# Performance work log

Measured on AMD Instinct MI355X. Metric: run time of the kernel, lower is better.

The kernel has to match this reference:

```python
import jax, jax.numpy as jnp
from jax import lax
import numpy as np

D_MODEL = 1024
BATCH = 8
SEQ = 4096
DEPTH = 4

HEAD_DIM = 64
N_HEADS_GROUP = 4
GROUP_WIDTH = N_HEADS_GROUP * HEAD_DIM
N_MIXERS = 4
D_MIX = N_MIXERS * GROUP_WIDTH
D_PLE = 256

RWKV_DECAY_RANK = 32
RWKV_ICL_RANK = 32
RWKV_GATE_RANK = 64
RWKV_GN_EPS = 64e-5
RWKV_WIDTHS = (GROUP_WIDTH, GROUP_WIDTH, GROUP_WIDTH, RWKV_DECAY_RANK, RWKV_ICL_RANK, RWKV_GATE_RANK)
D_IN_A = 3 * GROUP_WIDTH + RWKV_DECAY_RANK + RWKV_ICL_RANK + RWKV_GATE_RANK

GLA_KEY_DIM = 32
GLA_QK_WIDTH = N_HEADS_GROUP * GLA_KEY_DIM
GLA_GATE_RANK = 16
GLA_TAU = 16.0
GLA_CHUNK = 64
GLA_WIDTHS = (GLA_QK_WIDTH, GLA_QK_WIDTH, GROUP_WIDTH, GLA_GATE_RANK, GROUP_WIDTH)
D_IN_B = 2 * GLA_QK_WIDTH + 2 * GROUP_WIDTH + GLA_GATE_RANK

MLSTM_CONV = 4
MLSTM_CHUNK = 64
MLSTM_WIDTHS = (GROUP_WIDTH, GROUP_WIDTH, GROUP_WIDTH, GROUP_WIDTH, N_HEADS_GROUP, N_HEADS_GROUP)
D_IN_C = 4 * GROUP_WIDTH + 2 * N_HEADS_GROUP

MLA_Q_RANK = 256
MLA_KV_RANK = 128
MLA_NOPE = 64
MLA_ROPE = 32
MLA_V = HEAD_DIM
MLA_WIDTHS = (MLA_Q_RANK, MLA_KV_RANK, MLA_ROPE)
D_IN_D = MLA_Q_RANK + MLA_KV_RANK + MLA_ROPE
ROPE_THETA = 10000.0
ATTN_BLOCK = 128

D_IN = D_IN_A + D_IN_B + D_IN_C + D_IN_D

N_EXPERT_GROUPS = 4
EXPERTS_PER_GROUP = 8
N_EXPERTS = N_EXPERT_GROUPS * EXPERTS_PER_GROUP
TOP_K = 2
D_EXPERT = 512
MOE_BLOCK = 256

DN_ALPHA = (2.0 * DEPTH) ** 0.25
DN_BETA = (8.0 * DEPTH) ** -0.25
LN_EPS = 1e-5
NORM_EPS = 1e-6


def split_last(t, widths):
    return jnp.split(t, np.cumsum(widths)[:-1].tolist(), axis=-1)


def heads(t, d):
    return t.reshape(t.shape[:-1] + (t.shape[-1] // d, d))


def layer_norm(x, g, b, eps):
    xf = x.astype(jnp.float32)
    xc = xf - jnp.mean(xf, axis=-1, keepdims=True)
    y = xc * lax.rsqrt(jnp.mean(xc * xc, axis=-1, keepdims=True) + eps) * g
    if b is not None:
        y = y + b
    return y.astype(x.dtype)


def rms_norm(x, g, eps):
    xf = x.astype(jnp.float32)
    return (xf * lax.rsqrt(jnp.mean(xf * xf, axis=-1, keepdims=True) + eps) * g).astype(x.dtype)


def token_shift(x):
    return jnp.pad(x, ((0, 0), (1, 0), (0, 0)))[:, :-1]


def causal_depthwise_conv(x, w, b):
    width, ch = w.shape
    y = lax.conv_general_dilated(x, w[:, None, :].astype(x.dtype), window_strides=(1,),
                                 padding=((width - 1, 0),), dimension_numbers=('NWC', 'WIO', 'NWC'),
                                 feature_group_count=ch)
    return y + b


def rope_cos_sin(positions):
    inv_freq = ROPE_THETA ** (-jnp.arange(0, MLA_ROPE, 2, dtype=jnp.float32) / MLA_ROPE)
    ang = positions.astype(jnp.float32)[..., None] * inv_freq
    return jnp.cos(ang), jnp.sin(ang)


def apply_rope(x, cos, sin):
    x1, x2 = jnp.split(x, 2, axis=-1)
    return jnp.concatenate([x1 * cos - x2 * sin, x1 * sin + x2 * cos], axis=-1).astype(x.dtype)


def rwkv7_scan(r, w, k, v, a, b):
    bsz, _, nh, n = r.shape

    def step(state, inp):
        r_t, w_t, k_t, v_t, a_t, b_t = inp
        sa = jnp.einsum('bhvk,bhk->bhv', state, a_t)
        state = state * w_t[:, :, None, :] + sa[..., None] * b_t[:, :, None, :] + v_t[..., None] * k_t[:, :, None, :]
        return state, jnp.einsum('bhvk,bhk->bhv', state, r_t)

    seq = tuple(jnp.moveaxis(t, 1, 0) for t in (r, w, k, v, a, b))
    _, y = lax.scan(step, jnp.zeros((bsz, nh, n, n), jnp.float32), seq)
    return jnp.moveaxis(y, 0, 1)


def rwkv7_group(u, mu, w0, w_up, a0, a_up, g_up, k_k, k_a, r_k, gn_g, gn_b):
    bsz, s, _ = u.shape
    u = u + (token_shift(u) - u) * mu
    r, k, v, wd, ad, gd = split_last(u, RWKV_WIDTHS)
    log_neg_logw = -jax.nn.softplus(-(w0 + jnp.tanh(wd) @ w_up)) - 0.5
    decay = jnp.exp(-jnp.exp(log_neg_logw.astype(jnp.float32)))
    a = jax.nn.sigmoid(a0 + ad @ a_up)
    g = jax.nn.sigmoid(gd) @ g_up
    kk = heads(k * k_k, HEAD_DIM).astype(jnp.float32)
    kk = kk / jnp.maximum(jnp.sqrt(jnp.sum(kk * kk, axis=-1, keepdims=True)), 1e-12)
    k = k * (1.0 + (a - 1.0) * k_a)
    rh, kh, vh, ah = (heads(t, HEAD_DIM).astype(jnp.float32) for t in (r, k, v, a))
    y = rwkv7_scan(rh, heads(decay, HEAD_DIM), kh, vh, -kk, kk * ah)
    y = layer_norm(y, gn_g.reshape(N_HEADS_GROUP, HEAD_DIM), gn_b.reshape(N_HEADS_GROUP, HEAD_DIM), RWKV_GN_EPS)
    y = y + jnp.sum(rh * kh * r_k, axis=-1, keepdims=True) * vh
    return (y.reshape(bsz, s, GROUP_WIDTH) * g).astype(u.dtype)


def gla_chunked(q, k, v, log_a):
    bsz, s, nh, dk = q.shape
    dv = v.shape[-1]
    n = s // GLA_CHUNK

    def chunks(t):
        return jnp.moveaxis(t.astype(jnp.float32).reshape(bsz, n, GLA_CHUNK, nh, t.shape[-1]), 1, 0)

    causal = jnp.tril(jnp.ones((GLA_CHUNK, GLA_CHUNK), dtype=bool))[None, :, :, None, None]

    def step(state, inp):
        qc, kc, vc, lac = inp
        b = jnp.cumsum(lac, axis=1)
        rel = jnp.exp(jnp.where(causal, b[:, :, None] - b[:, None, :], -jnp.inf))
        scores = jnp.einsum('bihd,bjhd,bijhd->bhij', qc, kc, rel)
        o = jnp.einsum('bhij,bjhv->bihv', scores, vc) + jnp.einsum('bihd,bhdv->bihv', qc * jnp.exp(b), state)
        b_end = b[:, -1]
        state = state * jnp.exp(b_end)[..., None] + jnp.einsum('bjhd,bjhv->bhdv', kc * jnp.exp(b_end[:, None] - b), vc)
        return state, o

    _, o = lax.scan(step, jnp.zeros((bsz, nh, dk, dv), jnp.float32), (chunks(q), chunks(k), chunks(v), chunks(log_a)))
    return jnp.moveaxis(o, 0, 1).reshape(bsz, s, nh, dv)


def gla_group(u, alpha_up, alpha_b, norm_g):
    bsz, s, _ = u.shape
    q, k, v, ad, gate = split_last(u, GLA_WIDTHS)
    log_a = jax.nn.log_sigmoid((ad @ alpha_up + alpha_b).astype(jnp.float32)) / GLA_TAU
    o = gla_chunked(heads(q, GLA_KEY_DIM) * GLA_KEY_DIM ** -0.5, heads(k, GLA_KEY_DIM),
                    heads(v, HEAD_DIM), heads(log_a, GLA_KEY_DIM))
    o = rms_norm(o, norm_g.reshape(N_HEADS_GROUP, HEAD_DIM), NORM_EPS)
    return (o.reshape(bsz, s, GROUP_WIDTH) * jax.nn.silu(gate)).astype(u.dtype)


def mlstm_chunked(q, k, v, log_i, log_f):
    bsz, s, nh, d = q.shape
    c = MLSTM_CHUNK
    n = s // c

    def chunks(t):
        return jnp.moveaxis(t.reshape((bsz, n, c) + t.shape[2:]), 1, 0)

    causal = jnp.tril(jnp.ones((c, c), dtype=bool))

    def step(carry, inp):
        mem, nrm, m = carry
        qc, kc, vc, li, lf = inp
        li = jnp.swapaxes(li, 1, 2)
        f_cum = jnp.cumsum(jnp.swapaxes(lf, 1, 2), axis=-1)
        log_w = jnp.where(causal, f_cum[..., :, None] - f_cum[..., None, :] + li[..., None, :], -jnp.inf)
        log_carry = f_cum + m[..., None]
        m_row = jnp.maximum(jnp.max(log_w, axis=-1), log_carry)
        sc = jnp.einsum('bihd,bjhd->bhij', qc, kc) * jnp.exp(log_w - m_row[..., None])
        w_c = jnp.exp(log_carry - m_row)
        num = jnp.einsum('bhij,bjhd->bhid', sc, vc) + w_c[..., None] * jnp.einsum('bihd,bhde->bhie', qc, mem)
        den = jnp.sum(sc, axis=-1) + w_c * jnp.einsum('bihd,bhd->bhi', qc, nrm)
        h = num / jnp.maximum(jnp.abs(den), jnp.exp(-m_row))[..., None]
        f_end = f_cum[..., -1]
        log_kv = f_end[..., None] - f_cum + li
        m_new = jnp.maximum(f_end + m, jnp.max(log_kv, axis=-1))
        kw = jnp.exp(log_kv - m_new[..., None])
        carry_decay = jnp.exp(f_end + m - m_new)
        mem = carry_decay[..., None, None] * mem + jnp.einsum('bhj,bjhd,bjhe->bhde', kw, kc, vc)
        nrm = carry_decay[..., None] * nrm + jnp.einsum('bhj,bjhd->bhd', kw, kc)
        return (mem, nrm, m_new), jnp.swapaxes(h, 1, 2)

    init = (jnp.zeros((bsz, nh, d, d), jnp.float32), jnp.zeros((bsz, nh, d), jnp.float32),
            jnp.zeros((bsz, nh), jnp.float32))
    _, h = lax.scan(step, init, tuple(chunks(t) for t in (q, k, v, log_i, log_f)))
    return jnp.moveaxis(h, 0, 1).reshape(bsz, s, nh, d)


def mlstm_group(u, conv_w, conv_b, i_b, f_b, norm_g):
    bsz, s, _ = u.shape
    q, k, v, o, ig, fg = split_last(u, MLSTM_WIDTHS)
    qk = jax.nn.silu(causal_depthwise_conv(jnp.concatenate([q, k], axis=-1), conv_w, conv_b))
    q, k = jnp.split(qk, 2, axis=-1)
    log_i = (ig + i_b).astype(jnp.float32)
    log_f = jax.nn.log_sigmoid((fg + f_b).astype(jnp.float32))
    h = mlstm_chunked(heads(q, HEAD_DIM).astype(jnp.float32),
                      heads(k, HEAD_DIM).astype(jnp.float32) * HEAD_DIM ** -0.5,
                      heads(v, HEAD_DIM).astype(jnp.float32), log_i, log_f)
    h = layer_norm(h, norm_g.reshape(N_HEADS_GROUP, HEAD_DIM), None, LN_EPS)
    return (h.reshape(bsz, s, GROUP_WIDTH) * jax.nn.sigmoid(o)).astype(u.dtype)


def mla_group(u, cos, sin, q_norm_g, w_uq, kv_norm_g, w_ukv):
    bsz, s, _ = u.shape
    cq, ckv, kr = split_last(u, MLA_WIDTHS)
    q = heads(rms_norm(cq, q_norm_g, NORM_EPS) @ w_uq, MLA_NOPE + MLA_ROPE)
    kv = heads(rms_norm(ckv, kv_norm_g, NORM_EPS) @ w_ukv, MLA_NOPE + MLA_V)
    q_nope, q_rope = jnp.split(q, [MLA_NOPE], axis=-1)
    k_nope, v = jnp.split(kv, [MLA_NOPE], axis=-1)
# ... rest of the reference not shown
```

## Files before the change

### kernel.hip

```cpp
#ifndef CPU_TEST
#include <hip/hip_runtime.h>
#include <cstdio>
#include <cstdint>
#define HD __device__ __forceinline__
#define HDM __device__ __forceinline__
#define LANES 64
#else
#include <cmath>
#include <cstdio>
#include <cstdint>
#include <cstring>
#include <algorithm>
#define HD static inline
#define HDM inline
#define LANES 1
#endif

#define ONE_LAUNCH 1
#ifndef CFG_SMALL
constexpr int BATCH = 8, SEQ = 4096, DM = 1024, DEPTH = 4, DPLE = 256, DEXP = 512;
#else
constexpr int BATCH = 2, SEQ = 256, DM = 128, DEPTH = 2, DPLE = 32, DEXP = 128;
#endif
constexpr int T = BATCH * SEQ;
// ... 60 lines not shown
constexpr size_t WS_QK = WS_DEN + al256((size_t)T * 4 * 4);
constexpr size_t WS_GA = WS_QK + al256((size_t)T * 512 * 4);
constexpr size_t WS_LG = WS_GA + al256((size_t)T * 128 * 4);
constexpr size_t WS_AQ = WS_LG + al256((size_t)T * 8 * 4);
constexpr size_t WS_AK = WS_AQ + al256((size_t)T * 384 * 2);
constexpr size_t WS_AV = WS_AK + al256((size_t)T * 384 * 2);
constexpr size_t WS_RW_GG = WS_AV + al256((size_t)T * 256 * 2);
constexpr size_t WS_RW_VS = WS_RW_GG + al256((size_t)T * 256 * 2);
constexpr size_t WS_RW_BON = WS_RW_VS + al256((size_t)T * 256 * 2);
constexpr size_t WS_GLA_BLOB = WS_QK;
constexpr size_t WS_ML_BLOB = WS_RW_A;
constexpr size_t WS_MIXER_END = WS_RW_BON + al256((size_t)T * 4 * 4);
constexpr size_t WS_XG = WS_SCR;
constexpr size_t WS_H = WS_XG + al256((size_t)MAXROWS * DM * 2);
constexpr size_t WS_YBUF = WS_H + al256((size_t)MAXROWS * DEXP * 2);
constexpr size_t WS_PP = WS_YBUF + al256((size_t)2 * T * DM * 2);
constexpr size_t WS_TOKINFO = WS_PP + al256((size_t)T * DM * 2);
constexpr size_t WS_LIST = WS_TOKINFO + al256((size_t)T * 16);
constexpr size_t WS_ROWINFO = WS_LIST + al256((size_t)NEXP * T * 4);
constexpr size_t WS_ROWGATE = WS_ROWINFO + al256((size_t)MAXROWS * 4);
constexpr size_t WS_MOE_END = WS_ROWGATE + al256((size_t)MAXROWS * 4);
constexpr size_t WS_END = WS_MIXER_END > WS_MOE_END ? WS_MIXER_END : WS_MOE_END;
constexpr int CW_BAR = 4096;
constexpr int CW_ATT = 8192;
constexpr int CW_CNT = 16384;

struct Ctx {
    const void* in[N_IN];
    float* out;
    unsigned char* ws;
};
#ifndef CPU_TEST
typedef const __attribute__((address_space(4))) Ctx& CtxRef;
#else
typedef const Ctx& CtxRef;
#endif
#define INF(i) ((const float*)C.in[i])
#define WSP(T_, off) ((T_*)(C.ws + (off)))

#ifndef CPU_TEST
HD float dpp_f(float v, int sel) { const int x = __builtin_bit_cast(int, v); int y;
    if (sel == 0) y = __builtin_amdgcn_update_dpp(0, x, 0xB1, 0xF, 0xF, true);
    else if (sel == 1) y = __builtin_amdgcn_update_dpp(0, x, 0x4E, 0xF, 0xF, true);
    else if (sel == 2) y = __builtin_amdgcn_update_dpp(0, x, 0x141, 0xF, 0xF, true);
    else y = __builtin_amdgcn_update_dpp(0, x, 0x140, 0xF, 0xF, true);
    return __builtin_bit_cast(float, y); }
// ... 28 lines not shown
HD float softplusf_(float x) { return x > 15.f ? x : __logf(1.f + __expf(x)); }
#else
HD float softplusf_(float x) { return x > 20.f ? x : (x < -20.f ? expf(x) : log1pf(expf(x))); }
#endif
HD float siluf_(float x) { return x * sigmoidf_(x); }

HD int rowmap(int mode, int n) { return mode == 0 ? n : (mode == 1 ? (n >> 7) * 256 + (n & 127) : (n >> 7) * 256 + 128 + (n & 127)); }
HD void transpose_item(const float* W, int K, int N, int ldw, bf16_t* WT, int ldk, int mode, int item, int lane, wsh_t scr) {
    const int nblk = (N + 31) / 32, kb = item / nblk, nb = item % nblk, k0 = 64 * kb, n0 = 32 * nb;
    for (int idx = lane; idx < 2048; idx += LANES) { const int kk = idx >> 5, nn = idx & 31; const int n = n0 + nn;
        scr[kk * 33 + nn] = (n < N) ? W[(size_t)(k0 + kk) * ldw + n] : 0.f; }
    WSYNC();
    for (int idx = lane; idx < 256; idx += LANES) { const int n = idx >> 3, c = idx & 7;
        unsigned o[4];
        for (int j = 0; j < 4; ++j) o[j] = pk2(scr[(8 * c + 2 * j) * 33 + n], scr[(8 * c + 2 * j + 1) * 33 + n]);
        unsigned* dst = (unsigned*)(WT + (size_t)rowmap(mode, n0 + n) * ldk + k0 + 8 * c);
        dst[0] = o[0]; dst[1] = o[1]; dst[2] = o[2]; dst[3] = o[3]; }
    WSYNC();
}
HD void stage_convert(CtxRef C, int l, int gw, int ngw, int lane, wsh_t scr) {
    constexpr int NB_IN = DINP / 32;
    constexpr int I_IN = (DM / 64) * NB_IN, I_OUT = (DMIX / 64) * (DM / 32), I_PG = (DM / 64) * (DM / 32), I_PW = (DPLE / 64 > 0 ? DPLE / 64 : 1) * (DM / 32);
    constexpr int I_G1 = (DM / 64) * (DEXP / 32), I_D1 = (DEXP / 64) * (DM / 32);
    constexpr int NIT = I_IN + I_OUT + I_PG + I_PW + NEXP * (2 * I_G1 + I_D1);
    static_assert(DPLE % 32 == 0 && DEXP % 64 == 0, "shapes");
    for (int it = gw; it < NIT; it += ngw) {
        int r = it;
        if (r < I_IN) {
            const int nblk = NB_IN, kb = r / nblk, nb = r % nblk, k0 = 64 * kb, n0 = 32 * nb;
            const float* W = INF(I_WIN) + (size_t)l * DM * DIN; bf16_t* WT = WSP(bf16_t, WS_WIN);
            for (int idx = lane; idx < 2048; idx += LANES) { const int kk = idx >> 5, nn = idx & 31; const int n = n0 + nn;
                scr[kk * 33 + nn] = (n < DIN) ? W[(size_t)(k0 + kk) * DIN + n] : 0.f; }
            WSYNC();
            for (int idx = lane; idx < 256; idx += LANES) { const int n = idx >> 3, c = idx & 7; unsigned o[4];
                for (int j = 0; j < 4; ++j) o[j] = pk2(scr[(8 * c + 2 * j) * 33 + n], scr[(8 * c + 2 * j + 1) * 33 + n]);
                unsigned* dst = (unsigned*)(WT + (size_t)(n0 + n) * DM + k0 + 8 * c); dst[0] = o[0]; dst[1] = o[1]; dst[2] = o[2]; dst[3] = o[3]; }
            WSYNC();
            continue; }
        r -= I_IN;
        if (r < I_OUT) { transpose_item(INF(I_WOUT) + (size_t)l * DMIX * DM, DMIX, DM, DM, WSP(bf16_t, WS_WOUT), DMIX, 0, r, lane, scr); continue; } r -= I_OUT;
        if (r < I_PG) { transpose_item(INF(I_PLEG) + (size_t)l * DM * DM, DM, DM, DM, WSP(bf16_t, WS_WPG), DM, 0, r, lane, scr); continue; } r -= I_PG;
        if (r < I_PW) {
            if (DPLE >= 64) transpose_item(INF(I_PLEW) + (size_t)l * DPLE * DM, DPLE, DM, DM, WSP(bf16_t, WS_WP), DPLE, 0, r, lane, scr);
            continue; } r -= I_PW;
        const int e = r / (2 * I_G1 + I_D1); r -= e * (2 * I_G1 + I_D1);
        if (r < I_G1) { transpose_item(INF(I_WG) + ((size_t)l * NEXP + e) * DM * DEXP, DM, DEXP, DEXP, WSP(bf16_t, WS_WGU) + (size_t)e * 2 * DEXP * DM, DM, 1, r, lane, scr); continue; } r -= I_G1;
        if (r < I_G1) { transpose_item(INF(I_WU) + ((size_t)l * NEXP + e) * DM * DEXP, DM, DEXP, DEXP, WSP(bf16_t, WS_WGU) + (size_t)e * 2 * DEXP * DM, DM, 2, r, lane, scr); continue; } r -= I_G1;
// ... 385 lines not shown
        st8bf(o + (size_t)row * DEXP + hcol, v); }
};
struct EpiY {
    static constexpr bool PERM = true; static constexpr int MODE = 0;
    const int* rowinfo; const float* rowgate; bf16_t* o;
    HDM void put8(int row, int col, const float* a) const { const int ent = rowinfo[row]; if (ent < 0) return; const float g = rowgate[row];
        float v[8]; for (int j = 0; j < 8; ++j) v[j] = g * a[j]; st8bf(o + (size_t)ent * DM + col, v); }
};
struct EpiPre2 {
    static constexpr bool PERM = false; static constexpr int MODE = 0;
    const float* x1; const bf16_t* ybuf; const bf16_t* pp; const float* bg; float* o;
    HDM void put4(int row, int col, const float* a) const { const float al = dn_alpha(); const size_t i = (size_t)row * DM + col;
        const f4v xr = *(const f4v*)(x1 + i); const f4v bgv = *(const f4v*)(bg + col);
        const unsigned* y0 = (const unsigned*)(ybuf + (size_t)(2 * row) * DM + col); const unsigned* y1 = (const unsigned*)(ybuf + (size_t)(2 * row + 1) * DM + col); const unsigned* pq = (const unsigned*)(pp + i);
        const unsigned y00 = y0[0], y01 = y0[1], y10 = y1[0], y11 = y1[1], p0 = pq[0], p1 = pq[1];
        float yv[4] = { __builtin_bit_cast(float, y00 << 16) + __builtin_bit_cast(float, y10 << 16), __builtin_bit_cast(float, y00 & 0xffff0000u) + __builtin_bit_cast(float, y10 & 0xffff0000u),
                        __builtin_bit_cast(float, y01 << 16) + __builtin_bit_cast(float, y11 << 16), __builtin_bit_cast(float, y01 & 0xffff0000u) + __builtin_bit_cast(float, y11 & 0xffff0000u) };
        float pv[4] = { __builtin_bit_cast(float, p0 << 16), __builtin_bit_cast(float, p0 & 0xffff0000u), __builtin_bit_cast(float, p1 << 16), __builtin_bit_cast(float, p1 & 0xffff0000u) };
        f4v r; for (int j = 0; j < 4; ++j) r[j] = al * xr[j] + yv[j] + sigmoidf_(a[j] + bgv[j]) * pv[j];
        *(f4v*)(o + i) = r; }
};

#ifndef CPU_TEST
struct EpiQ {
    static constexpr bool PERM = true; static constexpr int MODE = 0;
    const float* rope; bf16_t* o;
    __device__ __forceinline__ void put8(int row, int col, const float* a) const {
        float p[8];
#pragma unroll
        for (int j = 0; j < 8; ++j) p[j] = __shfl_xor(a[j], 32);
        if (col >= 384) return;
        const float qscale = 0.10206207261596575f * 1.4426950408889634f;
        const int d0 = col % 96; float v[8];
        if (d0 < 64) {
#pragma unroll
            for (int j = 0; j < 8; ++j) v[j] = a[j] * qscale; }
        else { const int i0 = (d0 - 64) & 15; const bool x2 = (d0 - 64) >= 16; const float* rt = rope + (size_t)row * 32 + i0;
            const f4v c0 = *(const f4v*)rt, c1 = *(const f4v*)(rt + 4), s0 = *(const f4v*)(rt + 16), s1 = *(const f4v*)(rt + 20);
#pragma unroll
            for (int j = 0; j < 8; ++j) { const float c = j < 4 ? c0[j & 3] : c1[j & 3], s = j < 4 ? s0[j & 3] : s1[j & 3];
                v[j] = (x2 ? (p[j] * s + a[j] * c) : (a[j] * c - p[j] * s)) * qscale; } }
        st8bf(o + (size_t)row * 384 + col, v); }
};
struct EpiKV {
    static constexpr bool PERM = true; static constexpr int MODE = 0;
    bf16_t* k; bf16_t* v;
    __device__ __forceinline__ void put8(int row, int col, const float* a) const { const int h = col >> 7, d = col & 127;
        if (d < 64) st8bf(k + (size_t)row * 384 + h * 96 + d, a); else st8bf(v + (size_t)row * 256 + h * 64 + (d - 64), a); }
};
__device__ __forceinline__ void mla_token_pass(CtxRef C, int gw, int ngw, int lane) {
    const bf16_t* u = WSP(bf16_t, WS_U); const float* rope = WSP(float, WS_ROPE); float* rstd = WSP(float, WS_RSTD); bf16_t* K = WSP(bf16_t, WS_AK);
    for (int t = gw; t < T; t += ngw) {
        const bf16_t* ur = u + (size_t)t * DINP;
        float ssq = 0.f, sskv = 0.f;
        { const unsigned* p = (const unsigned*)(ur + UD_CQ) + 2 * lane; const unsigned w0 = p[0], w1 = p[1];
          const float a = __builtin_bit_cast(float, w0 << 16), b = __builtin_bit_cast(float, w0 & 0xffff0000u), c = __builtin_bit_cast(float, w1 << 16), d = __builtin_bit_cast(float, w1 & 0xffff0000u);
          ssq = (a * a + b * b) + (c * c + d * d); }
        { const unsigned w0 = ((const unsigned*)(ur + UD_CKV))[lane]; const float a = __builtin_bit_cast(float, w0 << 16), b = __builtin_bit_cast(float, w0 & 0xffff0000u); sskv = a * a + b * b; }
        ssq = wave_sum(ssq); sskv = wave_sum(sskv);
        if (lane == 0) { rstd[(size_t)t * 2] = 1.f / sqrtf(ssq * (1.f / 256.f) + NORM_EPS); rstd[(size_t)t * 2 + 1] = 1.f / sqrtf(sskv * (1.f / 128.f) + NORM_EPS); }
        { const int i = lane & 15, hh = lane >> 4; const float x1 = bf2f(ur[UD_KR + i]), x2 = bf2f(ur[UD_KR + 16 + i]); const float c = rope[(size_t)t * 32 + i], s = rope[(size_t)t * 32 + 16 + i];
          bf16_t* kd = K + (size_t)t * 384 + hh * 96 + 64; kd[i] = f2bf(x1 * c - x2 * s); kd[16 + i] = f2bf(x1 * s + x2 * c); }
    }
}
__device__ __forceinline__ void rwkv_prep_coop(CtxRef C, int l, __attribute__((address_space(3))) unsigned char* lds) {
    int tid = threadIdx.x; asm volatile("" : "+v"(tid));
    const int lane = tid & 63, w = __builtin_amdgcn_readfirstlane(tid >> 6);
    const bf16_t* u = WSP(bf16_t, WS_U);
    const float* mu = INF(I_MU) + l * DINA;
    float* oR = WSP(float, WS_RW_R); float* oW = WSP(float, WS_RW_W); float* oK = WSP(float, WS_RW_K); float* oV = WSP(float, WS_RW_V);
    float* oA = WSP(float, WS_RW_A); float* oB = WSP(float, WS_RW_B); float* oG = WSP(float, WS_RW_G);
    __attribute__((address_space(3))) float* act = (__attribute__((address_space(3))) float*)lds;
    const int h = w & 3, role = w >> 2, c = h * 64 + lane;
    float wc0[32], wc1[32];
    { const float* p0 = role == 0 ? INF(I_WUP) + l * 32 * GW + c : INF(I_GUP) + l * 64 * GW + c;
      const float* p1 = role == 0 ? INF(I_AUP) + l * 32 * GW + c : INF(I_GUP) + l * 64 * GW + 32 * GW + c;
#pragma unroll
      for (int j = 0; j < 32; ++j) { wc0[j] = p0[j * GW]; wc1[j] = p1[j * GW]; } }
    const float w0c = INF(I_W0)[l * GW + c], a0c = INF(I_A0)[l * GW + c], kkc = INF(I_KK)[l * GW + c], kac = INF(I_KA)[l * GW + c];
    const float mur = mu[UA_R + c], muk = mu[UA_K + c], muv = mu[UA_V + c];
    for (int unit = blockIdx.x; unit < T / 16; unit += gridDim.x) {
        const int t0 = unit * 16;
        { const int tk = tid >> 5, j0 = (tid & 31) * 4; const int t = t0 + tk; const bool first = (t % SEQ) == 0;
          const unsigned* pc = (const unsigned*)(u + (size_t)t * DINP + UA_WD + j0); const unsigned c0 = pc[0], c1 = pc[1];
          unsigned q0 = 0u, q1 = 0u; if (!first) { const unsigned* pp = (const unsigned*)(u + (size_t)(t - 1) * DINP + UA_WD + j0); q0 = pp[0]; q1 = pp[1]; }
// ... 332 lines not shown
typedef short s16x4 __attribute__((ext_vector_type(4)));
typedef float f32x16 __attribute__((ext_vector_type(16)));
typedef float f32x2_t __attribute__((ext_vector_type(2))); typedef __bf16 bf16x2_t __attribute__((ext_vector_type(2)));
typedef unsigned u32x4 __attribute__((ext_vector_type(4)));
typedef unsigned u32x2 __attribute__((ext_vector_type(2)));
#define ATT_LAS __attribute__((address_space(3)))
#define BAR_LDS() asm volatile("s_waitcnt lgkmcnt(0)\n\ts_barrier" ::: "memory")
constexpr int KP = 104, VP = 68;
constexpr int KBUF = 64 * KP * 2, VBUF = 64 * VP * 2;
constexpr int LDS_NEED = 2 * KBUF + 2 * VBUF;
__device__ __forceinline__ unsigned cvtpk(float lo, float hi) { f32x2_t v = {lo, hi}; bf16x2_t b = __builtin_convertvector(v, bf16x2_t); return __builtin_bit_cast(unsigned, b); }
__device__ __forceinline__ int crow(int r, int hi) { return (r & 3) + 8 * (r >> 2) + 4 * hi; }
__device__ __forceinline__ u32x4 scale8(const u32x4& w, float s) { u32x4 o;
#pragma unroll
    for (int j = 0; j < 4; ++j) o[j] = cvtpk(__builtin_bit_cast(float, w[j] << 16) * s, __builtin_bit_cast(float, w[j] & 0xffff0000u) * s);
    return o; }
__device__ __forceinline__ void unit(ATT_LAS unsigned char* lds, const bf16_t* Q, const bf16_t* K, const bf16_t* V, const float* rstd, bf16_t* mix, int b, int h, int qb) {
    int tid = threadIdx.x; asm volatile("" : "+v"(tid));
    const int lane = tid & 63, w = __builtin_amdgcn_readfirstlane(tid >> 6), r32 = lane & 31, hi = lane >> 5;
    const size_t tb = (size_t)b * SEQ;
    const int q = qb * 256 + w * 32 + r32;
    bf16x8 qr[6];
    { const bf16_t* qrow = Q + (tb + q) * 384 + h * 96 + 8 * hi;
      const float rq = rstd[(tb + q) * 2];
#pragma unroll
      for (int ks = 0; ks < 6; ++ks) qr[ks] = __builtin_bit_cast(bf16x8, scale8(*(const u32x4*)(qrow + 16 * ks), rq)); }
    f32x16 o0, o1;
#pragma unroll
    for (int r = 0; r < 16; ++r) { o0[r] = 0.f; o1[r] = 0.f; }
    float m = -1e30f, lsum = 0.f;
    const int NT = 4 * (qb + 1);
    const int kr0 = tid / 12, kp0 = tid % 12, kr1 = (tid + 512) / 12, kp1 = (tid + 512) % 12; const bool has1 = tid < 256;
    const int vk = tid >> 3, vp = tid & 7;
    const bf16_t* gK0 = K + (tb + kr0) * 384 + h * 96 + kp0 * 8; const bf16_t* gK1 = K + (tb + kr1) * 384 + h * 96 + kp1 * 8;
    const bf16_t* gV = V + (tb + vk) * 256 + h * 64 + vp * 8;
    u32x4 sk0, sk1, sv; sk1 = (u32x4){0u, 0u, 0u, 0u};
    const float* gR0 = rstd + (tb + kr0) * 2 + 1; const float* gR1 = rstd + (tb + kr1) * 2 + 1; const float* gRv = rstd + (tb + vk) * 2 + 1;
    float s0 = gR0[0], s1 = has1 ? gR1[0] : 0.f, s2 = gRv[0];
    sk0 = *(const u32x4*)gK0; if (has1) sk1 = *(const u32x4*)gK1; sv = *(const u32x4*)gV;
#define ATT_WRITE(buf) do { \
        if (kp0 < 8) sk0 = scale8(sk0, s0); if (kp1 < 8) sk1 = scale8(sk1, s1); sv = scale8(sv, s2); \
        *(ATT_LAS u32x4*)(lds + (buf) * KBUF + (kr0 * KP + kp0 * 8) * 2) = sk0; \
        if (has1) *(ATT_LAS u32x4*)(lds + (buf) * KBUF + (kr1 * KP + kp1 * 8) * 2) = sk1; \
        ATT_LAS unsigned short* vt_ = (ATT_LAS unsigned short*)(lds + 2 * KBUF + (buf) * VBUF); \
        _Pragma("unroll") for (int j = 0; j < 4; ++j) { vt_[(8 * vp + 2 * j) * VP + vk] = (unsigned short)(sv[j] & 0xffffu); vt_[(8 * vp + 2 * j + 1) * VP + vk] = (unsigned short)(sv[j] >> 16); } } while (0)
    ATT_WRITE(0);
    BAR_LDS();
    for (int t = 0; t < NT; ++t) {
        const int buf = t & 1;
        if (t + 1 < NT) { const size_t adv = (size_t)(t + 1) * 64; sk0 = *(const u32x4*)(gK0 + adv * 384); if (has1) sk1 = *(const u32x4*)(gK1 + adv * 384); sv = *(const u32x4*)(gV + adv * 256);
            s0 = gR0[adv * 2]; if (has1) s1 = gR1[adv * 2]; s2 = gRv[adv * 2]; }
        f32x16 p0, p1;
#pragma unroll
        for (int r = 0; r < 16; ++r) { p0[r] = 0.f; p1[r] = 0.f; }
        { ATT_LAS const unsigned char* kb = lds + buf * KBUF + (r32 * KP + 8 * hi) * 2;
#pragma unroll
          for (int ks = 0; ks < 6; ++ks) { const bf16x8 a0 = *(ATT_LAS const bf16x8*)(kb + ks * 32), a1 = *(ATT_LAS const bf16x8*)(kb + 32 * KP * 2 + ks * 32);
              p0 = __builtin_amdgcn_mfma_f32_32x32x16_bf16(a0, qr[ks], p0, 0, 0, 0); p1 = __builtin_amdgcn_mfma_f32_32x32x16_bf16(a1, qr[ks], p1, 0, 0, 0); } }
        if (t >= NT - 4) {
            const int k0 = t * 64;
#pragma unroll
            for (int r = 0; r < 16; ++r) { const int kk = k0 + crow(r, hi); if (kk > q) p0[r] = -1e30f; if (kk + 32 > q) p1[r] = -1e30f; } }
        float rm = p0[0];
#pragma unroll
        for (int r = 1; r < 16; ++r) rm = fmaxf(rm, p0[r]);
#pragma unroll
        for (int r = 0; r < 16; ++r) rm = fmaxf(rm, p1[r]);
        rm = fmaxf(rm, __shfl_xor(rm, 32));
        const float mn = fmaxf(m, rm); const float alpha = __builtin_amdgcn_exp2f(m - mn); m = mn;
        float ps = 0.f;
#pragma unroll
        for (int r = 0; r < 16; ++r) { p0[r] = __builtin_amdgcn_exp2f(p0[r] - mn); p1[r] = __builtin_amdgcn_exp2f(p1[r] - mn); ps += p0[r] + p1[r]; }
        lsum = lsum * alpha + ps;
#pragma unroll
        for (int r = 0; r < 16; ++r) { o0[r] *= alpha; o1[r] *= alpha; }
        { ATT_LAS const unsigned char* vb = lds + 2 * KBUF + buf * VBUF + (r32 * VP + 4 * hi) * 2;
#pragma unroll
          for (int s = 0; s < 4; ++s) {
              u32x4 pw;
              if (s == 0) pw = (u32x4){cvtpk(p0[0], p0[1]), cvtpk(p0[2], p0[3]), cvtpk(p0[4], p0[5]), cvtpk(p0[6], p0[7])};
              else if (s == 1) pw = (u32x4){cvtpk(p0[8], p0[9]), cvtpk(p0[10], p0[11]), cvtpk(p0[12], p0[13]), cvtpk(p0[14], p0[15])};
              else if (s == 2) pw = (u32x4){cvtpk(p1[0], p1[1]), cvtpk(p1[2], p1[3]), cvtpk(p1[4], p1[5]), cvtpk(p1[6], p1[7])};
              else pw = (u32x4){cvtpk(p1[8], p1[9]), cvtpk(p1[10], p1[11]), cvtpk(p1[12], p1[13]), cvtpk(p1[14], p1[15])};
              const bf16x8 pb = __builtin_bit_cast(bf16x8, pw);
              const u32x2 a00 = *(ATT_LAS const u32x2*)(vb + s * 32), a01 = *(ATT_LAS const u32x2*)(vb + s * 32 + 16);
              const u32x2 a10 = *(ATT_LAS const u32x2*)(vb + 32 * VP * 2 + s * 32), a11 = *(ATT_LAS const u32x2*)(vb + 32 * VP * 2 + s * 32 + 16);
              const bf16x8 va0 = __builtin_bit_cast(bf16x8, (u32x4){a00[0], a00[1], a01[0], a01[1]}), va1 = __builtin_bit_cast(bf16x8, (u32x4){a10[0], a10[1], a11[0], a11[1]});
              o0 = __builtin_amdgcn_mfma_f32_32x32x16_bf16(va0, pb, o0, 0, 0, 0); o1 = __builtin_amdgcn_mfma_f32_32x32x16_bf16(va1, pb, o1, 0, 0, 0); } }
        if (t + 1 < NT) ATT_WRITE(buf ^ 1);
        BAR_LDS();
    }
#undef ATT_WRITE
    lsum += __shfl_xor(lsum, 32);
    const float inv = 1.f / lsum;
    bf16_t* orow = mix + (tb + q) * DMIX + 768 + h * 64;
#pragma unroll
    for (int rg = 0; rg < 4; ++rg) {
        u32x2 w0 = {cvtpk(o0[4 * rg] * inv, o0[4 * rg + 1] * inv), cvtpk(o0[4 * rg + 2] * inv, o0[4 * rg + 3] * inv)};
        u32x2 w1 = {cvtpk(o1[4 * rg] * inv, o1[4 * rg + 1] * inv), cvtpk(o1[4 * rg + 2] * inv, o1[4 * rg + 3] * inv)};
        *(u32x2*)(orow + 8 * rg + 4 * hi) = w0; *(u32x2*)(orow + 32 + 8 * rg + 4 * hi) = w1; }
}
}
#endif

#ifndef CPU_TEST
namespace lin {
using att::bf16x8; using att::f32x16; using att::u32x4; using att::u32x2; using att::cvtpk; using att::crow;
constexpr int PT = 68;
template <int DK, int NDV> struct Lay {
    static constexpr int PQ = DK + 8;
    static constexpr int OFF_Q = 0, OFF_K = OFF_Q + 64 * PQ * 2, OFF_KH = OFF_K + 64 * PQ * 2, OFF_VT = OFF_KH + DK * PT * 2, OFF_DEC = OFF_VT + NDV * PT * 2, BUF = OFF_DEC + 256;
};
__device__ __forceinline__ bf16x8 ldA16(ATT_LAS const unsigned char* p) { return *(ATT_LAS const bf16x8*)p; }
__device__ __forceinline__ bf16x8 ldP8(ATT_LAS const unsigned char* p) { const u32x2 a = *(ATT_LAS const u32x2*)p, b = *(ATT_LAS const u32x2*)(p + 16); return __builtin_bit_cast(bf16x8, (u32x4){a[0], a[1], b[0], b[1]}); }
__device__ __forceinline__ bf16x8 pack8(const f32x16& x, int s) {
    u32x4 p;
// ... 581 lines not shown
#endif
#define IN(k) (((PHASE_MASK >> (k)) & 1) && lo <= p0 + (k) && p0 + (k) < hi)
#define LAUNDER() const __attribute__((address_space(4))) Args* ap_ = (const __attribute__((address_space(4))) Args*)__builtin_amdgcn_kernarg_segment_ptr(); asm volatile("" : "+s"(ap_)); CtxRef C = ap_->C; \
        int bxl_ = blockIdx.x; asm volatile("" : "+s"(bxl_)); const int bx = bxl_;     \
        int tid = threadIdx.x; asm volatile("" : "+v"(tid)); const int lane = tid & 63; const int wave = __builtin_amdgcn_readfirstlane(tid >> 6); const int gw = bx * NWAVES + wave; (void)gw; (void)lane; \
        wsh_t wsh = (wsh_t)(lds + wave * 16384); (void)wsh
#define SEAM(k) do { if (p0 + (k) + 1 < hi) xcd_barrier(bar); } while (0)
        if (IN(0)) { LAUNDER(); stage_convert(C, l, gw, ngw, lane, wsh); SEAM(0); }
        if (IN(1)) { LAUNDER();
            pg8::Gemm g{WSP(bf16_t, WS_XB), WSP(bf16_t, WS_WIN), DM, DM, DM};
            pg8::DenseOrder S{T / 256, DINP / 256, G, bx, (long)256 * DM * 2, (long)256 * DM * 2};
            EpiU E{WSP(bf16_t, WS_U)};
            pg8::gemm_phase(lds, g, S, E); SEAM(1); }
        if (IN(2)) { LAUNDER();
            {   pg8::Gemm g{WSP(bf16_t, WS_U) + UD_CQ, WSP(bf16_t, WS_WUQ), DINP, 256, 256};
                pg8::DenseOrder S{T / 256, 2, G, bx, (long)256 * DINP * 2, (long)256 * 256 * 2};
                EpiQ E{WSP(float, WS_ROPE), WSP(bf16_t, WS_AQ)};
                pg8::gemm_phase(lds, g, S, E); }
            {   pg8::Gemm g{WSP(bf16_t, WS_U) + UD_CKV, WSP(bf16_t, WS_WUKV), DINP, 256, 256};
                pg8::DenseOrder S{T / 256, 2, G, bx, (long)256 * DINP * 2, (long)256 * 256 * 2};
                EpiKV E{WSP(bf16_t, WS_AK), WSP(bf16_t, WS_AV)};
                pg8::gemm_phase(lds, g, S, E); }
            __syncthreads();
            mla_token_pass(C, gw, ngw, lane);
            SEAM(2); }
        if (IN(3)) { LAUNDER();
            lin::stage1_units<0>(lds, C, l, bx, G);
            lin::stage1_units<1>(lds, C, l, bx, G);
            for (int uu = bx; uu < BATCH * NH * (SEQ / 64); uu += G) { const int bh = uu / (SEQ / 64), ch = uu % (SEQ / 64); rw7::stage1_unit(lds, C, l, bh >> 2, bh & 3, ch); }
            SEAM(3); }
        if (IN(4)) { LAUNDER();
            if (bx < 32) rw7::stage2_run(lds, C, bx >> 2, bx & 3);
            else if (bx < 64) lin::stage2_run<0>(lds, C, (bx - 32) >> 2, (bx - 32) & 3);
            else if (bx < 96) lin::stage2_run<1>(lds, C, (bx - 64) >> 2, (bx - 64) & 3);
            else {
                LAS int* slot = (LAS int*)(lds + RING_BYTES + 512);
                unsigned* ctr = WSP(unsigned, WS_CTL) + CW_ATT + l * 64;
                constexpr int NQB = SEQ / 256, NUNIT = BATCH * NH * NQB;
                for (;;) {
                    if (tid == 0) *slot = (int)atomicAdd(ctr, 1u);
                    __syncthreads();
                    const int uidx = *slot;
                    __syncthreads();
                    if (uidx >= NUNIT) break;
                    const int qb = NQB - 1 - uidx / (BATCH * NH), bh = uidx % (BATCH * NH);
                    att::unit(lds, WSP(bf16_t, WS_AQ), WSP(bf16_t, WS_AK), WSP(bf16_t, WS_AV), WSP(float, WS_RSTD), WSP(bf16_t, WS_MIX), bh >> 2, bh & 3, qb);
                }
            }
            SEAM(4); }
        if (IN(5)) { LAUNDER(); stage_post_v(C, l, gw, ngw, lane); SEAM(5); }
        if (IN(6)) { LAUNDER();
            pg8::Gemm g{WSP(bf16_t, WS_MIX), WSP(bf16_t, WS_WOUT), DMIX, DMIX, DMIX};
            pg8::DenseOrder S{T / 256, DM / 256, G, bx, (long)256 * DMIX * 2, (long)256 * DMIX * 2};
            EpiPre1 E{l == 0 ? INF(I_X) : WSP(float, WS_X), C.out};
            pg8::gemm_phase(lds, g, S, E); SEAM(6); }
        if (IN(7)) { LAUNDER(); ln1_router_coop(C, l, lds); SEAM(7); }
        if (IN(8)) { LAUNDER();
            stage_gather_v(C, l, gw, ngw, lane);
            pg8::Gemm g{WSP(bf16_t, WS_PB), WSP(bf16_t, WS_WP), DPLE, DPLE, DPLE};
            pg8::DenseOrder S{T / 256, DM / 256, G, bx, (long)256 * DPLE * 2, (long)256 * DPLE * 2};
            EpiPP E{WSP(bf16_t, WS_PP)};
            pg8::gemm_phase(lds, g, S, E); SEAM(8); }
        if (IN(9)) { LAUNDER();
            pg8::Gemm g{WSP(bf16_t, WS_XG), WSP(bf16_t, WS_WGU), DM, DM, DM};
            const int ntile = moe_fill_table(C, l, tbl, tid);
            pg8::MoeOrder S{tbl, ntile, 2 * DEXP / 256, G, bx, (long)256 * DM * 2, (long)256 * DM * 2, (long)2 * DEXP * DM * 2};
            EpiH E{WSP(bf16_t, WS_H)};
            pg8::gemm_phase(lds, g, S, E); SEAM(9); }
        if (IN(10)) { LAUNDER();
            pg8::Gemm g{WSP(bf16_t, WS_H), WSP(bf16_t, WS_WD), DEXP, DEXP, DEXP};
            const int ntile = moe_fill_table(C, l, tbl, tid);
// ... 81 lines not shown
```

Baseline: 7.588 ms.

## Overlap MoE weight conversion with attention stage and prescale MLA Q/K/V

```diff
diff --git a/kernel.hip b/kernel.hip
--- a/kernel.hip
+++ b/kernel.hip
@@ -106,6 +106,7 @@
 constexpr size_t WS_MOE_END = WS_ROWGATE + al256((size_t)MAXROWS * 4);
 constexpr size_t WS_END = WS_MIXER_END > WS_MOE_END ? WS_MIXER_END : WS_MOE_END;
 constexpr int CW_BAR = 4096;
+constexpr int CW_CVQ = 12288;
 constexpr int CW_ATT = 8192;
 constexpr int CW_CNT = 16384;
 
@@ -180,7 +181,11 @@
     constexpr int NB_IN = DINP / 32;
     constexpr int I_IN = (DM / 64) * NB_IN, I_OUT = (DMIX / 64) * (DM / 32), I_PG = (DM / 64) * (DM / 32), I_PW = (DPLE / 64 > 0 ? DPLE / 64 : 1) * (DM / 32);
     constexpr int I_G1 = (DM / 64) * (DEXP / 32), I_D1 = (DEXP / 64) * (DM / 32);
+#ifndef CPU_TEST
+    constexpr int NIT = I_IN + I_OUT + I_PG + I_PW;
+#else
     constexpr int NIT = I_IN + I_OUT + I_PG + I_PW + NEXP * (2 * I_G1 + I_D1);
+#endif
     static_assert(DPLE % 32 == 0 && DEXP % 64 == 0, "shapes");
     for (int it = gw; it < NIT; it += ngw) {
         int r = it;
@@ -612,6 +617,49 @@
 };
 
 #ifndef CPU_TEST
+struct CvItem { const float* W; bf16_t* WT; int ldw, ldk, mode, k0, n0; };
+__device__ __forceinline__ bool cv_decode(CtxRef C, int l, int r, CvItem& it) {
+    constexpr int I_G1 = (DM / 64) * (DEXP / 32), I_D1 = (DEXP / 64) * (DM / 32), PER_E = 2 * I_G1 + I_D1;
+    if (r >= NEXP * PER_E) return false;
+    const int e = r / PER_E; r -= e * PER_E;
+    if (r < 2 * I_G1) { const bool up = r >= I_G1; if (up) r -= I_G1; it.W = INF(up ? I_WU : I_WG) + ((size_t)l * NEXP + e) * DM * DEXP; it.WT = WSP(bf16_t, WS_WGU) + (size_t)e * 2 * DEXP * DM; it.ldw = DEXP; it.ldk = DM; it.mode = up ? 2 : 1;
+        const int nblk = DEXP / 32; it.k0 = 64 * (r / nblk); it.n0 = 32 * (r % nblk); }
+    else { r -= 2 * I_G1; it.W = INF(I_WD) + ((size_t)l * NEXP + e) * DEXP * DM; it.WT = WSP(bf16_t, WS_WD) + (size_t)e * DM * DEXP; it.ldw = DM; it.ldk = DEXP; it.mode = 0;
+        const int nblk = DM / 32; it.k0 = 64 * (r / nblk); it.n0 = 32 * (r % nblk); }
+    return true;
+}
+__device__ __forceinline__ void convert_moe_queue(CtxRef C, int l, int lane, wsh_t scr) {
+    unsigned* ctr = WSP(unsigned, WS_CTL) + CW_CVQ + l * 64;
+    const int lr = lane >> 3, lc = (lane & 7) * 4;
+    constexpr int CHUNK = 16;
+    f4v ld[8]; CvItem cur, nxt; bool have; int nextid = 0, endid = 0;
+#define CV_GRAB(IT, OK) do { if (nextid == endid) { unsigned b_ = 0; if (lane == 0) b_ = atomicAdd(ctr, (unsigned)CHUNK); nextid = __builtin_amdgcn_readfirstlane((int)b_); endid = nextid + CHUNK; } OK = cv_decode(C, l, nextid, IT); ++nextid; } while (0)
+#define CV_LOAD(IT) do { _Pragma("unroll") for (int i = 0; i < 8; ++i) ld[i] = *(const f4v*)((IT).W + (size_t)((IT).k0 + lr + 8 * i) * (IT).ldw + (IT).n0 + lc); } while (0)
+    CV_GRAB(cur, have);
+    if (have) CV_LOAD(cur);
+    while (have) {
+#pragma unroll
+        for (int i = 0; i < 8; ++i) { const int kk = lr + 8 * i;
+#pragma unroll
+            for (int j = 0; j < 4; ++j) scr[kk * 33 + lc + j] = ld[i][j]; }
+        bool hn; CV_GRAB(nxt, hn);
+        if (hn) CV_LOAD(nxt);
+        WSYNC();
+#pragma unroll
+        for (int q = 0; q < 4; ++q) { const int idx = lane + 64 * q; const int n = idx >> 3, c = idx & 7;
+            u4v o;
+#pragma unroll
+            for (int j = 0; j < 4; ++j) o[j] = pk2(scr[(8 * c + 2 * j) * 33 + n], scr[(8 * c + 2 * j + 1) * 33 + n]);
+            *(u4v*)(cur.WT + (size_t)rowmap(cur.mode, cur.n0 + n) * cur.ldk + cur.k0 + 8 * c) = o; }
+        WSYNC();
+        cur = nxt; have = hn;
+    }
+#undef CV_GRAB
+#undef CV_LOAD
+}
+#endif
+
+#ifndef CPU_TEST
 struct EpiQ {
     static constexpr bool PERM = true; static constexpr int MODE = 0;
     const float* rope; bf16_t* o;
@@ -639,18 +687,29 @@
         if (d < 64) st8bf(k + (size_t)row * 384 + h * 96 + d, a); else st8bf(v + (size_t)row * 256 + h * 64 + (d - 64), a); }
 };
 __device__ __forceinline__ void mla_token_pass(CtxRef C, int gw, int ngw, int lane) {
-    const bf16_t* u = WSP(bf16_t, WS_U); const float* rope = WSP(float, WS_ROPE); float* rstd = WSP(float, WS_RSTD); bf16_t* K = WSP(bf16_t, WS_AK);
+    const bf16_t* u = WSP(bf16_t, WS_U); const float* rope = WSP(float, WS_ROPE); bf16_t* K = WSP(bf16_t, WS_AK); bf16_t* Q = WSP(bf16_t, WS_AQ); bf16_t* V = WSP(bf16_t, WS_AV);
     for (int t = gw; t < T; t += ngw) {
         const bf16_t* ur = u + (size_t)t * DINP;
+        u4v qv = {0u, 0u, 0u, 0u}, kv = {0u, 0u, 0u, 0u};
+        bf16_t* qp = Q + (size_t)t * 384 + lane * 8; if (lane < 48) qv = *(const u4v*)qp;
+        bf16_t* kp = (lane < 32) ? K + (size_t)t * 384 + (lane >> 3) * 96 + (lane & 7) * 8 : V + (size_t)t * 256 + (lane - 32) * 8; kv = *(const u4v*)kp;
         float ssq = 0.f, sskv = 0.f;
         { const unsigned* p = (const unsigned*)(ur + UD_CQ) + 2 * lane; const unsigned w0 = p[0], w1 = p[1];
           const float a = __builtin_bit_cast(float, w0 << 16), b = __builtin_bit_cast(float, w0 & 0xffff0000u), c = __builtin_bit_cast(float, w1 << 16), d = __builtin_bit_cast(float, w1 & 0xffff0000u);
           ssq = (a * a + b * b) + (c * c + d * d); }
         { const unsigned w0 = ((const unsigned*)(ur + UD_CKV))[lane]; const float a = __builtin_bit_cast(float, w0 << 16), b = __builtin_bit_cast(float, w0 & 0xffff0000u); sskv = a * a + b * b; }
+        const int i = lane & 15, hh = lane >> 4; const float x1 = bf2f(ur[UD_KR + i]), x2 = bf2f(ur[UD_KR + 16 + i]); const float c = rope[(size_t)t * 32 + i], s = rope[(size_t)t * 32 + 16 + i];
         ssq = wave_sum(ssq); sskv = wave_sum(sskv);
-        if (lane == 0) { rstd[(size_t)t * 2] = 1.f / sqrtf(ssq * (1.f / 256.f) + NORM_EPS); rstd[(size_t)t * 2 + 1] = 1.f / sqrtf(sskv * (1.f / 128.f) + NORM_EPS); }
-        { const int i = lane & 15, hh = lane >> 4; const float x1 = bf2f(ur[UD_KR + i]), x2 = bf2f(ur[UD_KR + 16 + i]); const float c = rope[(size_t)t * 32 + i], s = rope[(size_t)t * 32 + 16 + i];
-          bf16_t* kd = K + (size_t)t * 384 + hh * 96 + 64; kd[i] = f2bf(x1 * c - x2 * s); kd[16 + i] = f2bf(x1 * s + x2 * c); }
+        const float rq = 1.f / sqrtf(ssq * (1.f / 256.f) + NORM_EPS), rkv = 1.f / sqrtf(sskv * (1.f / 128.f) + NORM_EPS);
+        if (lane < 48) { u4v o;
+#pragma unroll
+            for (int j = 0; j < 4; ++j) o[j] = pk2(__builtin_bit_cast(float, qv[j] << 16) * rq, __builtin_bit_cast(float, qv[j] & 0xffff0000u) * rq);
+            *(u4v*)qp = o; }
+        { u4v o;
+#pragma unroll
+          for (int j = 0; j < 4; ++j) o[j] = pk2(__builtin_bit_cast(float, kv[j] << 16) * rkv, __builtin_bit_cast(float, kv[j] & 0xffff0000u) * rkv);
+          *(u4v*)kp = o; }
+        { bf16_t* kd = K + (size_t)t * 384 + hh * 96 + 64; kd[i] = f2bf(x1 * c - x2 * s); kd[16 + i] = f2bf(x1 * s + x2 * c); }
     }
 }
 __device__ __forceinline__ void rwkv_prep_coop(CtxRef C, int l, __attribute__((address_space(3))) unsigned char* lds) {
@@ -1029,76 +1088,72 @@
     const int q = qb * 256 + w * 32 + r32;
     bf16x8 qr[6];
     { const bf16_t* qrow = Q + (tb + q) * 384 + h * 96 + 8 * hi;
-      const float rq = rstd[(tb + q) * 2];
-#pragma unroll
-      for (int ks = 0; ks < 6; ++ks) qr[ks] = __builtin_bit_cast(bf16x8, scale8(*(const u32x4*)(qrow + 16 * ks), rq)); }
+#pragma unroll
+      for (int ks = 0; ks < 6; ++ks) qr[ks] = *(const bf16x8*)(qrow + 16 * ks); }
     f32x16 o0, o1;
 #pragma unroll
     for (int r = 0; r < 16; ++r) { o0[r] = 0.f; o1[r] = 0.f; }
-    float m = -1e30f, lsum = 0.f;
+    float lsum = 0.f;
     const int NT = 4 * (qb + 1);
     const int kr0 = tid / 12, kp0 = tid % 12, kr1 = (tid + 512) / 12, kp1 = (tid + 512) % 12; const bool has1 = tid < 256;
     const int vk = tid >> 3, vp = tid & 7;
-    const bf16_t* gK0 = K + (tb + kr0) * 384 + h * 96 + kp0 * 8; const bf16_t* gK1 = K + (tb + kr1) * 384 + h * 96 + kp1 * 8;
+    const bf16_t* gK0 = K + (tb + kr0) * 384 + h * 96 + kp0 * 8; const bf16_t* gK1 = has1 ? K + (tb + kr1) * 384 + h * 96 + kp1 * 8 : gK0;
     const bf16_t* gV = V + (tb + vk) * 256 + h * 64 + vp * 8;
-    u32x4 sk0, sk1, sv; sk1 = (u32x4){0u, 0u, 0u, 0u};
-    const float* gR0 = rstd + (tb + kr0) * 2 + 1; const float* gR1 = rstd + (tb + kr1) * 2 + 1; const float* gRv = rstd + (tb + vk) * 2 + 1;
-    float s0 = gR0[0], s1 = has1 ? gR1[0] : 0.f, s2 = gRv[0];
-    sk0 = *(const u32x4*)gK0; if (has1) sk1 = *(const u32x4*)gK1; sv = *(const u32x4*)gV;
-#define ATT_WRITE(buf) do { \
-        if (kp0 < 8) sk0 = scale8(sk0, s0); if (kp1 < 8) sk1 = scale8(sk1, s1); sv = scale8(sv, s2); \
-        *(ATT_LAS u32x4*)(lds + (buf) * KBUF + (kr0 * KP + kp0 * 8) * 2) = sk0; \
-        if (has1) *(ATT_LAS u32x4*)(lds + (buf) * KBUF + (kr1 * KP + kp1 * 8) * 2) = sk1; \
+    struct StageSet { u32x4 k0, k1, v; };
+    StageSet SA, SB; SA.k1 = (u32x4){0u, 0u, 0u, 0u}; SB.k1 = SA.k1;
+#define ATT_LOAD(S, tile) do { const size_t adv = (size_t)(tile) * 64; S.k0 = *(const u32x4*)(gK0 + adv * 384); S.k1 = *(const u32x4*)(gK1 + adv * 384); S.v = *(const u32x4*)(gV + adv * 256); } while (0)
+#define ATT_WRITE(S, buf) do { \
+        *(ATT_LAS u32x4*)(lds + (buf) * KBUF + (kr0 * KP + kp0 * 8) * 2) = S.k0; \
+        if (has1) *(ATT_LAS u32x4*)(lds + (buf) * KBUF + (kr1 * KP + kp1 * 8) * 2) = S.k1; \
         ATT_LAS unsigned short* vt_ = (ATT_LAS unsigned short*)(lds + 2 * KBUF + (buf) * VBUF); \
-        _Pragma("unroll") for (int j = 0; j < 4; ++j) { vt_[(8 * vp + 2 * j) * VP + vk] = (unsigned short)(sv[j] & 0xffffu); vt_[(8 * vp + 2 * j + 1) * VP + vk] = (unsigned short)(sv[j] >> 16); } } while (0)
-    ATT_WRITE(0);
+        _Pragma("unroll") for (int j = 0; j < 4; ++j) { vt_[(8 * vp + 2 * j) * VP + vk] = (unsigned short)(S.v[j] & 0xffffu); vt_[(8 * vp + 2 * j + 1) * VP + vk] = (unsigned short)(S.v[j] >> 16); } } while (0)
+    ATT_LOAD(SA, 0); ATT_WRITE(SA, 0); ATT_LOAD(SB, 1); ATT_LOAD(SA, 2);
     BAR_LDS();
-    for (int t = 0; t < NT; ++t) {
-        const int buf = t & 1;
-        if (t + 1 < NT) { const size_t adv = (size_t)(t + 1) * 64; sk0 = *(const u32x4*)(gK0 + adv * 384); if (has1) sk1 = *(const u32x4*)(gK1 + adv * 384); sv = *(const u32x4*)(gV + adv * 256);
-            s0 = gR0[adv * 2]; if (has1) s1 = gR1[adv * 2]; s2 = gRv[adv * 2]; }
-        f32x16 p0, p1;
-#pragma unroll
-        for (int r = 0; r < 16; ++r) { p0[r] = 0.f; p1[r] = 0.f; }
-        { ATT_LAS const unsigned char* kb = lds + buf * KBUF + (r32 * KP + 8 * hi) * 2;
-#pragma unroll
-          for (int ks = 0; ks < 6; ++ks) { const bf16x8 a0 = *(ATT_LAS const bf16x8*)(kb + ks * 32), a1 = *(ATT_LAS const bf16x8*)(kb + 32 * KP * 2 + ks * 32);
-              p0 = __builtin_amdgcn_mfma_f32_32x32x16_bf16(a0, qr[ks], p0, 0, 0, 0); p1 = __builtin_amdgcn_mfma_f32_32x32x16_bf16(a1, qr[ks], p1, 0, 0, 0); } }
-        if (t >= NT - 4) {
-            const int k0 = t * 64;
-#pragma unroll
-            for (int r = 0; r < 16; ++r) { const int kk = k0 + crow(r, hi); if (kk > q) p0[r] = -1e30f; if (kk + 32 > q) p1[r] = -1e30f; } }
-        float rm = p0[0];
-#pragma unroll
-        for (int r = 1; r < 16; ++r) rm = fmaxf(rm, p0[r]);
-#pragma unroll
-        for (int r = 0; r < 16; ++r) rm = fmaxf(rm, p1[r]);
-        rm = fmaxf(rm, __shfl_xor(rm, 32));
-        const float mn = fmaxf(m, rm); const float alpha = __builtin_amdgcn_exp2f(m - mn); m = mn;
-        float ps = 0.f;
-#pragma unroll
-        for (int r = 0; r < 16; ++r) { p0[r] = __builtin_amdgcn_exp2f(p0[r] - mn); p1[r] = __builtin_amdgcn_exp2f(p1[r] - mn); ps += p0[r] + p1[r]; }
-        lsum = lsum * alpha + ps;
-#pragma unroll
-        for (int r = 0; r < 16; ++r) { o0[r] *= alpha; o1[r] *= alpha; }
-        { ATT_LAS const unsigned char* vb = lds + 2 * KBUF + buf * VBUF + (r32 * VP + 4 * hi) * 2;
-#pragma unroll
-          for (int s = 0; s < 4; ++s) {
-              u32x4 pw;
-              if (s == 0) pw = (u32x4){cvtpk(p0[0], p0[1]), cvtpk(p0[2], p0[3]), cvtpk(p0[4], p0[5]), cvtpk(p0[6], p0[7])};
-              else if (s == 1) pw = (u32x4){cvtpk(p0[8], p0[9]), cvtpk(p0[10], p0[11]), cvtpk(p0[12], p0[13]), cvtpk(p0[14], p0[15])};
-              else if (s == 2) pw = (u32x4){cvtpk(p1[0], p1[1]), cvtpk(p1[2], p1[3]), cvtpk(p1[4], p1[5]), cvtpk(p1[6], p1[7])};
-              else pw = (u32x4){cvtpk(p1[8], p1[9]), cvtpk(p1[10], p1[11]), cvtpk(p1[12], p1[13]), cvtpk(p1[14], p1[15])};
-              const bf16x8 pb = __builtin_bit_cast(bf16x8, pw);
-              const u32x2 a00 = *(ATT_LAS const u32x2*)(vb + s * 32), a01 = *(ATT_LAS const u32x2*)(vb + s * 32 + 16);
-              const u32x2 a10 = *(ATT_LAS const u32x2*)(vb + 32 * VP * 2 + s * 32), a11 = *(ATT_LAS const u32x2*)(vb + 32 * VP * 2 + s * 32 + 16);
-              const bf16x8 va0 = __builtin_bit_cast(bf16x8, (u32x4){a00[0], a00[1], a01[0], a01[1]}), va1 = __builtin_bit_cast(bf16x8, (u32x4){a10[0], a10[1], a11[0], a11[1]});
-              o0 = __builtin_amdgcn_mfma_f32_32x32x16_bf16(va0, pb, o0, 0, 0, 0); o1 = __builtin_amdgcn_mfma_f32_32x32x16_bf16(va1, pb, o1, 0, 0, 0); } }
-        if (t + 1 < NT) ATT_WRITE(buf ^ 1);
-        BAR_LDS();
-    }
+    float mref = 0.f;
+    f32x16 negm;
+#pragma unroll
+    for (int r = 0; r < 16; ++r) negm[r] = 0.f;
+#define ATT_STEP(t, SW) do { const int buf = (t) & 1; \
+          \
+        bf16x8 kf0[6], kf1[6]; \
+        { ATT_LAS const unsigned char* kb = lds + buf * KBUF + (r32 * KP + 8 * hi) * 2; \
+          _Pragma("unroll") for (int ks = 0; ks < 6; ++ks) { kf0[ks] = *(ATT_LAS const bf16x8*)(kb + ks * 32); kf1[ks] = *(ATT_LAS const bf16x8*)(kb + 32 * KP * 2 + ks * 32); } } \
+        __builtin_amdgcn_sched_barrier(0); \
+        f32x16 p0 = __builtin_amdgcn_mfma_f32_32x32x16_bf16(kf0[0], qr[0], negm, 0, 0, 0), p1 = __builtin_amdgcn_mfma_f32_32x32x16_bf16(kf1[0], qr[0], negm, 0, 0, 0); \
+        _Pragma("unroll") for (int ks = 1; ks < 6; ++ks) { p0 = __builtin_amdgcn_mfma_f32_32x32x16_bf16(kf0[ks], qr[ks], p0, 0, 0, 0); p1 = __builtin_amdgcn_mfma_f32_32x32x16_bf16(kf1[ks], qr[ks], p1, 0, 0, 0); } \
+        u32x2 vr[4][4]; \
+        { ATT_LAS const unsigned char* vb = lds + 2 * KBUF + buf * VBUF + (r32 * VP + 4 * hi) * 2; \
+          _Pragma("unroll") for (int s = 0; s < 4; ++s) { vr[s][0] = *(ATT_LAS const u32x2*)(vb + s * 32); vr[s][1] = *(ATT_LAS const u32x2*)(vb + s * 32 + 16); \
+              vr[s][2] = *(ATT_LAS const u32x2*)(vb + 32 * VP * 2 + s * 32); vr[s][3] = *(ATT_LAS const u32x2*)(vb + 32 * VP * 2 + s * 32 + 16); } } \
+        __builtin_amdgcn_sched_barrier(0); \
+        if ((t) >= NT - 4) { const int k0 = (t) * 64; \
+            _Pragma("unroll") for (int r = 0; r < 16; ++r) { const int kk = k0 + crow(r, hi); if (kk > q) p0[r] = -1e30f; if (kk + 32 > q) p1[r] = -1e30f; } } \
+        float rm = __builtin_fmaxf(p0[0], p1[0]), rm2 = __builtin_fmaxf(p0[1], p1[1]); \
+        _Pragma("unroll") for (int r = 2; r < 16; r += 2) { rm = __builtin_fmaxf(__builtin_fmaxf(rm, p0[r]), p1[r]); rm2 = __builtin_fmaxf(__builtin_fmaxf(rm2, p0[r + 1]), p1[r + 1]); } \
+        rm = __builtin_fmaxf(rm, rm2); \
+        { auto rr = __builtin_amdgcn_permlane32_swap(__float_as_uint(rm), __float_as_uint(rm), false, false); rm = fmaxf(__uint_as_float(rr[0]), __uint_as_float(rr[1])); } \
+        if ((t) == 0 || __any(rm > 8.f)) { const float dl = ((t) == 0) ? rm : fmaxf(rm, 0.f); mref += dl; const float f = __builtin_amdgcn_exp2f(-dl); lsum *= f; \
+            _Pragma("unroll") for (int r = 0; r < 16; ++r) { p0[r] -= dl; p1[r] -= dl; o0[r] *= f; o1[r] *= f; negm[r] = -mref; } } \
+        float ps = 0.f; \
+        _Pragma("unroll") for (int r = 0; r < 16; ++r) { p0[r] = __builtin_amdgcn_exp2f(p0[r]); p1[r] = __builtin_amdgcn_exp2f(p1[r]); ps += p0[r] + p1[r]; } \
+        lsum += ps; \
+        _Pragma("unroll") for (int s = 0; s < 4; ++s) { \
+              u32x4 pw; \
+              if (s == 0) pw = (u32x4){cvtpk(p0[0], p0[1]), cvtpk(p0[2], p0[3]), cvtpk(p0[4], p0[5]), cvtpk(p0[6], p0[7])}; \
+              else if (s == 1) pw = (u32x4){cvtpk(p0[8], p0[9]), cvtpk(p0[10], p0[11]), cvtpk(p0[12], p0[13]), cvtpk(p0[14], p0[15])}; \
+              else if (s == 2) pw = (u32x4){cvtpk(p1[0], p1[1]), cvtpk(p1[2], p1[3]), cvtpk(p1[4], p1[5]), cvtpk(p1[6], p1[7])}; \
+              else pw = (u32x4){cvtpk(p1[8], p1[9]), cvtpk(p1[10], p1[11]), cvtpk(p1[12], p1[13]), cvtpk(p1[14], p1[15])}; \
+              const bf16x8 pb = __builtin_bit_cast(bf16x8, pw); \
+              const bf16x8 va0 = __builtin_bit_cast(bf16x8, (u32x4){vr[s][0][0], vr[s][0][1], vr[s][1][0], vr[s][1][1]}), va1 = __builtin_bit_cast(bf16x8, (u32x4){vr[s][2][0], vr[s][2][1], vr[s][3][0], vr[s][3][1]}); \
+              o0 = __builtin_amdgcn_mfma_f32_32x32x16_bf16(va0, pb, o0, 0, 0, 0); o1 = __builtin_amdgcn_mfma_f32_32x32x16_bf16(va1, pb, o1, 0, 0, 0); } \
+        if ((t) + 1 < NT) ATT_WRITE(SW, buf ^ 1); \
+        ATT_LOAD(SW, ((t) + 3 < NT) ? (t) + 3 : NT - 1);            \
+        BAR_LDS(); } while (0)
+    for (int t = 0; t < NT; t += 2) { ATT_STEP(t, SB); ATT_STEP(t + 1, SA); }
+#undef ATT_STEP
+#undef ATT_LOAD
 #undef ATT_WRITE
-    lsum += __shfl_xor(lsum, 32);
+    { auto rr = __builtin_amdgcn_permlane32_swap(__float_as_uint(lsum), __float_as_uint(lsum), false, false); lsum = __uint_as_float(rr[0]) + __uint_as_float(rr[1]); }
     const float inv = 1.f / lsum;
     bf16_t* orow = mix + (tb + q) * DMIX + 768 + h * 64;
 #pragma unroll
@@ -1726,9 +1781,10 @@
                 EpiKV E{WSP(bf16_t, WS_AK), WSP(bf16_t, WS_AV)};
                 pg8::gemm_phase(lds, g, S, E); }
             __syncthreads();
-            mla_token_pass(C, gw, ngw, lane);
             SEAM(2); }
         if (IN(3)) { LAUNDER();
+            mla_token_pass(C, gw, ngw, lane);
+            __syncthreads();
             lin::stage1_units<0>(lds, C, l, bx, G);
             lin::stage1_units<1>(lds, C, l, bx, G);
             for (int uu = bx; uu < BATCH * NH * (SEQ / 64); uu += G) { const int bh = uu / (SEQ / 64), ch = uu % (SEQ / 64); rw7::stage1_unit(lds, C, l, bh >> 2, bh & 3, ch); }
@@ -1751,6 +1807,8 @@
                     att::unit(lds, WSP(bf16_t, WS_AQ), WSP(bf16_t, WS_AK), WSP(bf16_t, WS_AV), WSP(float, WS_RSTD), WSP(bf16_t, WS_MIX), bh >> 2, bh & 3, qb);
                 }
             }
+            __syncthreads();
+            convert_moe_queue(C, l, lane, wsh);
             SEAM(4); }
         if (IN(5)) { LAUNDER(); stage_post_v(C, l, gw, ngw, lane); SEAM(5); }
         if (IN(6)) { LAUNDER();
```

New measurement: 7.107 ms. 6.3% less time.
